# Optimization experiments

Hardware: AMD Instinct MI355X
Metric: run time of the kernel (lower is better)

The kernel has to match this reference:

```python
"""Hybrid decoder trunk: two layers of parallel head-group token mixing (Hymba style) plus a squared-ReLU MLP.

Each layer:
  h   = RMSNorm(x)
  P   = h @ w_in      single combined input projection; its columns are partitioned into
        [conv B | conv C | conv h | ret q | ret k | ret v | ret gate | mla c_q | mla c_kv | mla k_rope]
  A   = B * dwconv3(C * h_conv)                       short gated causal convolution, 256 channels
  Rt  = swish(g) * GroupRMS(chunkwise retention)      4 heads, per-head decay gamma_h
  M   = multi-head latent attention (low-rank q / kv, decoupled rotary key, QK-norm), 8 heads
  x   = x + concat(A, Rt, M) @ w_out                  single output projection
  x   = x + relu(RMSNorm(x) @ w_mlp_in)^2 @ w_mlp_out
16 learned meta tokens are prepended before layer 1 (positions 0..15) and dropped at the end.

Inputs:  x (BATCH, SEQ, D_MODEL) float32 and per-layer parameters stacked on a leading DEPTH axis.
Output:  (BATCH, SEQ, D_MODEL).
"""
import math
import jax, jax.numpy as jnp
from jax import lax

D_MODEL = 1024
BATCH = 32
SEQ = 2048
DEPTH = 2

N_META = 16
CHUNK = 128
Q_BLOCK = 128
CONV_W = 256
CONV_K = 3
RET_HEADS = 4
RET_DK = 64
RET_DV = 64
MLA_HEADS = 8
MLA_NOPE = 64
MLA_ROPE = 32
MLA_V = 64
MLA_QK = MLA_NOPE + MLA_ROPE
Q_LORA = 256
KV_LORA = 128
MIX_OUT = CONV_W + RET_HEADS * RET_DV + MLA_HEADS * MLA_V
D_FF = 4 * D_MODEL
ROPE_BASE = 10000.0
NORM_EPS = 1e-6
IN_SIZES = (CONV_W, CONV_W, CONV_W,
            RET_HEADS * RET_DK, RET_HEADS * RET_DK, RET_HEADS * RET_DV, RET_HEADS * RET_DV,
            Q_LORA, KV_LORA, MLA_ROPE)
D_IN = sum(IN_SIZES)


def rms_norm(x, g):
    xf = x.astype(jnp.float32)
    y = xf * lax.rsqrt(jnp.mean(jnp.square(xf), axis=-1, keepdims=True) + NORM_EPS)
    return (y * g.astype(jnp.float32)).astype(x.dtype)


def rope_tables(n_pos, dim, dtype):
    inv = 1.0 / (ROPE_BASE ** (jnp.arange(0, dim, 2, dtype=jnp.float32) / dim))
    ang = jnp.arange(n_pos, dtype=jnp.float32)[:, None] * inv[None, :]
    return jnp.cos(ang).astype(dtype), jnp.sin(ang).astype(dtype)


def apply_rope(x, cos, sin):
    x1, x2 = jnp.split(x, 2, axis=-1)
    c = cos[None, :, None, :]
    s = sin[None, :, None, :]
    return jnp.concatenate([x1 * c - x2 * s, x2 * c + x1 * s], axis=-1)


def causal_dwconv(u, w):
    return lax.conv_general_dilated(
        u, w[:, None, :].astype(u.dtype), window_strides=(1,), padding=[(CONV_K - 1, 0)],
        dimension_numbers=('NWC', 'WIO', 'NWC'), feature_group_count=u.shape[-1])


def chunkwise_retention(q, k, v):
    B, T, H, dk = q.shape
    dv = v.shape[-1]
    pad = CHUNK - N_META
    f32 = jnp.float32
    padw = ((0, 0), (pad, 0), (0, 0), (0, 0))
    qp = jnp.pad(q.astype(f32), padw)
    kp = jnp.pad(k.astype(f32), padw)
    vp = jnp.pad(v.astype(f32), padw)
    n = (T + pad) // CHUNK

    def to_chunks(a):
        return a.reshape(B, n, CHUNK, H, a.shape[-1]).transpose(1, 0, 3, 2, 4)

    log_g = jnp.log1p(-jnp.exp2(-5.0 - jnp.arange(H, dtype=f32)))
    idx = jnp.arange(CHUNK, dtype=f32)
    diff = idx[:, None] - idx[None, :]
    decay = jnp.where(diff >= 0, jnp.exp(jnp.maximum(diff, 0.0)[None] * log_g[:, None, None]), 0.0)
    xi = jnp.exp((idx[None, :] + 1.0) * log_g[:, None])[..., None]
    zeta = jnp.exp((CHUNK - 1.0 - idx[None, :]) * log_g[:, None])[..., None]
    chunk_decay = jnp.exp(CHUNK * log_g)[:, None, None]

    def step(state, xs):
        qc, kc, vc = xs
        scores = jnp.einsum('bhid,bhjd->bhij', qc, kc) * decay
        inner = jnp.einsum('bhij,bhje->bhie', scores, vc)
        cross = jnp.einsum('bhid,bhde->bhie', qc, state) * xi
        new_state = chunk_decay * state + jnp.einsum('bhjd,bhje->bhde', kc * zeta, vc)
        return new_state, inner + cross

    state0 = jnp.zeros((B, H, dk, dv), f32)
    _, out = lax.scan(step, state0, (to_chunks(qp), to_chunks(kp), to_chunks(vp)))
    out = out.transpose(1, 0, 3, 2, 4).reshape(B, n * CHUNK, H, dv)[:, pad:]
    return out.astype(q.dtype)


def block_causal_attention(q, k, v):
    T = q.shape[1]
    scale = 1.0 / math.sqrt(q.shape[-1])
    bounds = [(0, N_META)] + [(s, min(s + Q_BLOCK, T)) for s in range(N_META, T, Q_BLOCK)]
    outs = []
    for s, e in bounds:
        qb, kb, vb = q[:, s:e], k[:, :e], v[:, :e]
        logits = jnp.einsum('bqhd,bkhd->bhqk', qb, kb).astype(jnp.float32) * scale
        mask = jnp.arange(e)[None, :] <= jnp.arange(s, e)[:, None]
        p = jax.nn.softmax(jnp.where(mask, logits, -jnp.inf), axis=-1).astype(vb.dtype)
        outs.append(jnp.einsum('bhqk,bkhd->bqhd', p, vb))
    return jnp.concatenate(outs, axis=1)


def hybrid_layer(x, cos_r, sin_r, cos_m, sin_m, attn_norm_g, w_in, conv_w, ret_gn_g,
                 q_norm_g, w_uq, kv_norm_g, w_ukv, q_head_norm_g, k_head_norm_g, w_out,
                 mlp_norm_g, w_mlp_in, w_mlp_out):
    B, T, _ = x.shape
    h = rms_norm(x, attn_norm_g)
    proj = h @ w_in
    offs = []
    acc = 0
    for sz in IN_SIZES[:-1]:
        acc += sz
        offs.append(acc)
    cb, cc, ch, rq, rk, rv, rg, cq, ckv, kr = jnp.split(proj, offs, axis=-1)

    y_conv = cb * causal_dwconv(cc * ch, conv_w)

    q_r = apply_rope(rq.reshape(B, T, RET_HEADS, RET_DK), cos_r, sin_r)
    k_r = apply_rope(rk.reshape(B, T, RET_HEADS, RET_DK), cos_r, sin_r) * (RET_DK ** -0.5)
    v_r = rv.reshape(B, T, RET_HEADS, RET_DV)
    o_r = rms_norm(chunkwise_retention(q_r, k_r, v_r), ret_gn_g)
    y_ret = jax.nn.silu(rg) * o_r.reshape(B, T, RET_HEADS * RET_DV)

    q_m = (rms_norm(cq, q_norm_g) @ w_uq).reshape(B, T, MLA_HEADS, MLA_QK)
    kv = (rms_norm(ckv, kv_norm_g) @ w_ukv).reshape(B, T, MLA_HEADS, MLA_NOPE + MLA_V)
    k_nope, v_m = kv[..., :MLA_NOPE], kv[..., MLA_NOPE:]
    k_rope = jnp.broadcast_to(kr[:, :, None, :], (B, T, MLA_HEADS, MLA_ROPE))
    k_m = jnp.concatenate([k_nope, k_rope], axis=-1)
    q_m = rms_norm(q_m, q_head_norm_g)
    k_m = rms_norm(k_m, k_head_norm_g)
    q_m = jnp.concatenate([q_m[..., :MLA_NOPE], apply_rope(q_m[..., MLA_NOPE:], cos_m, sin_m)], axis=-1)
    k_m = jnp.concatenate([k_m[..., :MLA_NOPE], apply_rope(k_m[..., MLA_NOPE:], cos_m, sin_m)], axis=-1)
    y_mla = block_causal_attention(q_m, k_m, v_m).reshape(B, T, MLA_HEADS * MLA_V)

    x = x + jnp.concatenate([y_conv, y_ret, y_mla], axis=-1) @ w_out

    u = rms_norm(x, mlp_norm_g) @ w_mlp_in
    return x + jnp.square(jax.nn.relu(u)) @ w_mlp_out


def setup_inputs(seed: int = 0) -> dict:
    key = jax.random.key(seed)
    ks = jax.random.split(key, 16)
    nrm = jax.random.normal

    def gain(k, shape):
        return 1.0 + 0.02 * nrm(k, shape, jnp.float32)

    return {
        "x": nrm(ks[0], (BATCH, SEQ, D_MODEL), jnp.float32),
        "meta_tokens": nrm(ks[1], (N_META, D_MODEL), jnp.float32),
        "attn_norm_g": gain(ks[2], (DEPTH, D_MODEL)),
        "w_in": nrm(ks[3], (DEPTH, D_MODEL, D_IN), jnp.float32) * D_MODEL ** -0.5,
        "conv_w": nrm(ks[4], (DEPTH, CONV_K, CONV_W), jnp.float32) * CONV_K ** -0.5,
        "ret_gn_g": gain(ks[5], (DEPTH, RET_HEADS, RET_DV)),
        "q_norm_g": gain(ks[6], (DEPTH, Q_LORA)),
        "w_uq": nrm(ks[7], (DEPTH, Q_LORA, MLA_HEADS * MLA_QK), jnp.float32) * Q_LORA ** -0.5,
        "kv_norm_g": gain(ks[8], (DEPTH, KV_LORA)),
        "w_ukv": nrm(ks[9], (DEPTH, KV_LORA, MLA_HEADS * (MLA_NOPE + MLA_V)), jnp.float32) * KV_LORA ** -0.5,
        "q_head_norm_g": gain(ks[10], (DEPTH, MLA_QK)),
        "k_head_norm_g": gain(ks[11], (DEPTH, MLA_QK)),
        "w_out": nrm(ks[12], (DEPTH, MIX_OUT, D_MODEL), jnp.float32) * MIX_OUT ** -0.5,
        "mlp_norm_g": gain(ks[13], (DEPTH, D_MODEL)),
        "w_mlp_in": nrm(ks[14], (DEPTH, D_MODEL, D_FF), jnp.float32) * D_MODEL ** -0.5,
        "w_mlp_out": nrm(ks[15], (DEPTH, D_FF, D_MODEL), jnp.float32) * D_FF ** -0.5,
    }


def reference(x, meta_tokens, attn_norm_g, w_in, conv_w, ret_gn_g, q_norm_g, w_uq, kv_norm_g,
              w_ukv, q_head_norm_g, k_head_norm_g, w_out, mlp_norm_g, w_mlp_in, w_mlp_out):
    B = x.shape[0]
    meta = jnp.broadcast_to(meta_tokens.astype(x.dtype)[None], (B, N_META, D_MODEL))
    h = jnp.concatenate([meta, x], axis=1)
    T = h.shape[1]
    cos_r, sin_r = rope_tables(T, RET_DK, h.dtype)
    cos_m, sin_m = rope_tables(T, MLA_ROPE, h.dtype)
    for l in range(DEPTH):
        h = hybrid_layer(h, cos_r, sin_r, cos_m, sin_m, attn_norm_g[l], w_in[l], conv_w[l],
                         ret_gn_g[l], q_norm_g[l], w_uq[l], kv_norm_g[l], w_ukv[l],
                         q_head_norm_g[l], k_head_norm_g[l], w_out[l], mlp_norm_g[l],
                         w_mlp_in[l], w_mlp_out[l])
    return h[:, N_META:]
```

## Files before the change

### kernel.hip

```cpp
#include <hip/hip_runtime.h>
#include <hip/hip_cooperative_groups.h>
#include <cstdio>
#include <cstdint>
#include <cmath>
namespace cg = cooperative_groups;
#ifndef MK_MULTI
#define MK_MULTI 0
#endif
namespace pg8 {
#define PG8_LAS __attribute__((address_space(3)))
typedef unsigned short bf16_t;
typedef short bf16x8 __attribute__((ext_vector_type(8)));
typedef float f32x4 __attribute__((ext_vector_type(4)));
typedef unsigned u32x4 __attribute__((ext_vector_type(4)));
typedef unsigned u32x2 __attribute__((ext_vector_type(2)));
constexpr int BM = 256, BK = 64, HALF = 128, HTB = HALF * BK * 2  , STAGE_BYTES = 8 * HTB, NXCD = 8, WGM = 8;

__host__ __device__ __forceinline__ int lds_byte(int r, int c) { const int st = (r >> 4) * 2 + (c >> 5), rr = r & 15, cc = c & 31, ob = rr * 64 + cc * 2; return st * 1024 + (ob ^ (((ob >> 9) & 1) << 5)); }
__host__ __device__ __forceinline__ void stage_rc(int b, int& R, int& C) { const int st = b / 1024, sb = b % 1024, swz = sb ^ (((sb >> 9) & 1) << 5); R = (st >> 1) * 16 + swz / 64; C = (st & 1) * 32 + (swz % 64) / 2; }
__host__ __device__ __forceinline__ int perm32(int rho) { const int n = rho >> 4, i = rho & 15; return 8 * (i >> 2) + 4 * n + (i & 3); }

__device__ __forceinline__ int opaque_tid() { int t = threadIdx.x; asm volatile("" : "+v"(t)); return t; }
struct Unit { int pm, pn; };
struct Gemm { const bf16_t* A; const bf16_t* Bt; int M, N, K, lda; };
// ... 36 lines not shown
                        *(u32x4*)(rowp + bj * HALF) = w; }
                    if (sstile) { part += __shfl_xor(part, 16); part += __shfl_xor(part, 32); if (fq == 0) (sstile == 1 ? ssq : sskv)[(size_t)row * 4 + wc] = part; }
                }
        } else {
            const int col0 = u.pn * BM + wc * 32 + 4 * fq; const bool toout = mode == 3;
#pragma unroll
            for (int ai = 0; ai < 2; ++ai)
#pragma unroll
                for (int m = 0; m < 4; ++m) { const int r = u.pm * BM + ai * HALF + wr * 64 + m * 16 + fr; const float* xp = xin + (size_t)r * 1024 + col0;
                    float* op = (toout ? out : X) + (size_t)r * 1024 + col0; const bool wr_ok = true;
                    bf16_t* bp = xb + (size_t)r * 1024 + col0; float part = 0.f;
#pragma unroll
                    for (int bj = 0; bj < 2; ++bj)
#pragma unroll
                        for (int n = 0; n < 2; ++n) { const f32x4 v = *(const f32x4*)(xp + bj * HALF + n * 16) + acc[ai][bj][m][n]; if (wr_ok) *(f32x4*)(op + bj * HALF + n * 16) = v;
                            if (!toout) { part += (v[0] * v[0] + v[1] * v[1]) + (v[2] * v[2] + v[3] * v[3]); u32x2 w; w.x = cvt_pk_bf16(v[0], v[1]); w.y = cvt_pk_bf16(v[2], v[3]); *(u32x2*)(bp + bj * HALF + n * 16) = w; } }
                    if (!toout) { part += __shfl_xor(part, 16); part += __shfl_xor(part, 32); if (fq == 0) ssx[(size_t)r * 16 + u.pn * 4 + wc] = part; }
                    asm volatile("" ::: "memory"); }
        }
    }
};

template <class Epi, class Sched, bool ALIGN_EPI = false, bool SP2 = false>
__device__ __forceinline__ void gemm_phase(PG8_LAS unsigned char* lds, const Gemm g, const Sched& S, const Epi& E) {
    const int tid = opaque_tid(), wid = __builtin_amdgcn_readfirstlane(tid >> 6), lane = tid & 63, wr = wid >> 2, wc = wid & 3, fr = lane & 15, fq = lane >> 4;
    const int K = g.K, nt = K / BK;
    unsigned voffA[2], voffB[2];
#pragma unroll
    for (int i = 0; i < 2; ++i) { int R, C; stage_rc(tid * 16 + i * 8192, R, C); const int Rb = E.perm ? ((R & ~31) + perm32(R & 31)) : R;
        voffA[i] = (unsigned)(R * g.lda + C) * 2u; voffB[i] = (unsigned)(Rb * K + C) * 2u; }
    const size_t kstep = (size_t)(BK * 2);
    const size_t hstepA = (size_t)HALF * g.lda * 2, hstepB = (size_t)HALF * K * 2;
    const size_t tstepA = 2 * hstepA, tstepB = 2 * hstepB;
    const unsigned ldsw = (unsigned)wid * 1024u;
    const int aoff = lds_byte(wr * 64 + fr, fq * 8), boff = lds_byte(wc * 32 + fr, fq * 8);
#define PG8_SA(b, h) (((b) * 2 + (h)) * HTB)
#define PG8_SB(b, h) ((4 + (b) * 2 + (h)) * HTB)
#define PG8_STAGE(bufoff, gbase, voff) do { _Pragma("unroll") for (int _i = 0; _i < 2; ++_i) \
        __builtin_amdgcn_global_load_lds((const unsigned*)((const char*)(gbase) + (voff)[_i]), (PG8_LAS unsigned*)(lds + (bufoff) + ldsw + _i * 8192), 16, 0, 0); } while (0)
#define PG8_LDA(dst, b, h) do { _Pragma("unroll") for (int m = 0; m < 4; ++m) _Pragma("unroll") for (int k = 0; k < 2; ++k) dst[m][k] = *(const PG8_LAS bf16x8*)(lds + PG8_SA(b, h) + aoff + m * 2048 + k * 1024); } while (0)
#define PG8_LDB(dst, b, h) do { _Pragma("unroll") for (int n = 0; n < 2; ++n) _Pragma("unroll") for (int k = 0; k < 2; ++k) dst[n][k] = *(const PG8_LAS bf16x8*)(lds + PG8_SB(b, h) + boff + n * 2048 + k * 1024); } while (0)
#define PG8_MMA(ai, bj, At, Bt) do { __builtin_amdgcn_s_setprio(1); _Pragma("unroll") for (int m = 0; m < 4; ++m) _Pragma("unroll") for (int n = 0; n < 2; ++n) _Pragma("unroll") for (int k = 0; k < 2; ++k) \
        acc[ai][bj][m][n] = __builtin_amdgcn_mfma_f32_16x16x32_bf16(Bt[n][k], At[m][k], acc[ai][bj][m][n], 0, 0, 0); __builtin_amdgcn_s_setprio(0); } while (0)
#define PG8_WAIT_V(n) asm volatile("s_waitcnt vmcnt(" #n ")" ::: "memory")
#define PG8_WAIT_L(n) asm volatile("s_waitcnt lgkmcnt(" #n ")" ::: "memory")
#define PG8_BAR __builtin_amdgcn_s_barrier()
#define PG8_SCHED __builtin_amdgcn_sched_barrier(0)
    Unit cur, nxt; int ui = 0;
// ... 115 lines not shown
              WS_KV + (size_t)M * 1024 * 2 <= WS_SSX && WS_H + (size_t)M * DFF * 2 <= WS_SSX && WS_SSX + (size_t)M * 64 <= WS_SSQ && WS_SSQ + (size_t)M * 16 <= WS_SSKV && WS_SSKV + (size_t)M * 16 <= WS_END, "d_ws map");
constexpr int NWAVES = 8, LDS_BYTES = 147456;

__device__ __forceinline__ unsigned f2bf(float f) { unsigned u = __builtin_bit_cast(unsigned, f); return (u + 0x7fffu + ((u >> 16) & 1u)) >> 16; }
__device__ __forceinline__ unsigned pk2(float lo, float hi) { return f2bf(lo) | (f2bf(hi) << 16); }
__device__ __forceinline__ float bflo(unsigned w) { return __uint_as_float(w << 16); }
__device__ __forceinline__ float bfhi(unsigned w) { return __uint_as_float(w & 0xffff0000u); }
__device__ __forceinline__ float bf1(bf16 h) { return __uint_as_float((unsigned)h << 16); }
__device__ __forceinline__ float wave_sum(float v) {
#pragma unroll
    for (int o = 1; o < 64; o <<= 1) v += __shfl_xor(v, o);
    return v;
}
__device__ __forceinline__ float half_sum(float v) {
#pragma unroll
    for (int o = 1; o < 32; o <<= 1) v += __shfl_xor(v, o);
    return v;
}

namespace att {
typedef float f32x2_t __attribute__((ext_vector_type(2))); typedef __bf16 bf16x2_t __attribute__((ext_vector_type(2)));
__device__ __forceinline__ unsigned cvtpk(float lo, float hi) { f32x2_t v = {lo, hi}; bf16x2_t b = __builtin_convertvector(v, bf16x2_t); return __builtin_bit_cast(unsigned, b); }
constexpr int VP = 144;
template <int DQK, bool SM>
__device__ __forceinline__ void unit(LAS unsigned char* lds, const bf16* Q, int ldq, const bf16* K, int ldk, const bf16* V, int ldv, bf16* O, int ldo,
                                     const bf16* G, int ldg, const float* gain, float lg2, int b, int q0, int qend) {
    constexpr int KP = DQK * 2 + 16, CH = DQK / 8, ND = DQK / 16, KB = 64 * KP, VB = 64 * VP;
    const int tid = pg8::opaque_tid(), lane = tid & 63, wid = __builtin_amdgcn_readfirstlane(tid >> 6), r32 = lane & 31, hi = lane >> 5;
    LAS unsigned char* Kb = lds; LAS unsigned char* Vb = lds + 2 * KB;
    const int q0w = q0 + 32 * wid, tq = q0w + r32;
    const bool wact = q0w < qend;
    bf16x8 qr[ND];
    const int qrow = rowof(b, tq < TT ? tq : TT - 1);
    { const bf16* qp = Q + (size_t)qrow * ldq + 8 * hi;
#pragma unroll
      for (int d0 = 0; d0 < ND; ++d0) qr[d0] = *(const bf16x8*)(qp + 16 * d0); }
    const int ntiles = (qend - 1) / 64 + 1;
    const int kkey0 = tid / CH, kch0 = tid % CH, kkey1 = (tid + 512) / CH, kch1 = (tid + 512) % CH;
    const bool has2 = (64 * CH > 512) && (tid + 512 < 64 * CH);
    const int vkey = tid & 63, vch = tid >> 6;
    const int pr32 = (r32 & 0x13) | ((r32 & 4) << 1) | ((r32 & 8) >> 1);
    u32x4 kreg0, kreg1 = {0u, 0u, 0u, 0u}, vreg;
#define ATT_LOAD(j) do { int r0_ = 64 * (j) + kkey0; r0_ = r0_ < TT ? r0_ : TT - 1; kreg0 = *(const u32x4*)(K + (size_t)rowof(b, r0_) * ldk + 8 * kch0); \
        if (has2) { int r1_ = 64 * (j) + kkey1; r1_ = r1_ < TT ? r1_ : TT - 1; kreg1 = *(const u32x4*)(K + (size_t)rowof(b, r1_) * ldk + 8 * kch1); } \
        int rv_ = 64 * (j) + vkey; rv_ = rv_ < TT ? rv_ : TT - 1; vreg = *(const u32x4*)(V + (size_t)rowof(b, rv_) * ldv + 8 * vch); } while (0)
#define ATT_STORE(buf) do { *(LAS u32x4*)(Kb + (buf) * KB + kkey0 * KP + 16 * kch0) = kreg0; if (has2) *(LAS u32x4*)(Kb + (buf) * KB + kkey1 * KP + 16 * kch1) = kreg1; \
        LAS unsigned char* vd_ = Vb + (buf) * VB + (8 * vch) * VP + 2 * vkey; \
        _Pragma("unroll") for (int i_ = 0; i_ < 8; ++i_) { const unsigned w_ = vreg[i_ >> 1]; *(LAS unsigned short*)(vd_ + i_ * VP) = (unsigned short)((i_ & 1) ? (w_ >> 16) : (w_ & 0xffffu)); } } while (0)
    f32x16 o0, o1;
#pragma unroll
    for (int r = 0; r < 16; ++r) { o0[r] = 0.f; o1[r] = 0.f; }
    float m_run = -INFINITY, l_run = 0.f;
    ATT_LOAD(0); ATT_STORE(0); __syncthreads();
    for (int j = 0; j < ntiles; ++j) {
        const int buf = j & 1;
        if (j + 1 < ntiles) ATT_LOAD(j + 1);
        if (wact && 64 * j <= q0w + 31) {
            const LAS unsigned char* kb = Kb + buf * KB + pr32 * KP + 16 * hi;
            f32x16 s0, s1;
#pragma unroll
            for (int r = 0; r < 16; ++r) { s0[r] = 0.f; s1[r] = 0.f; }
#pragma unroll
            for (int d0 = 0; d0 < ND; ++d0) {
                const bf16x8 k0 = *(const LAS bf16x8*)(kb + 32 * d0), k1 = *(const LAS bf16x8*)(kb + 32 * KP + 32 * d0);
                s0 = __builtin_amdgcn_mfma_f32_32x32x16_bf16(k0, qr[d0], s0, 0, 0, 0);
                s1 = __builtin_amdgcn_mfma_f32_32x32x16_bf16(k1, qr[d0], s1, 0, 0, 0);
            }
            const int kbase = 64 * j + 8 * hi;
            if (SM) {
                if (64 * j + 63 > q0w) {
#pragma unroll
                    for (int r = 0; r < 16; ++r) { const int kk = kbase + 16 * (r >> 3) + (r & 7); if (kk > tq) s0[r] = -INFINITY; if (kk + 32 > tq) s1[r] = -INFINITY; }
                }
                float mx = fmaxf(s0[0], s1[0]);
#pragma unroll
                for (int r = 1; r < 16; ++r) mx = fmaxf(mx, fmaxf(s0[r], s1[r]));
                mx = fmaxf(mx, __shfl_xor(mx, 32));
                const float mn = fmaxf(m_run, mx), alpha = __builtin_amdgcn_exp2f(m_run - mn); m_run = mn;
                float ps = 0.f;
#pragma unroll
                for (int r = 0; r < 16; ++r) { s0[r] = __builtin_amdgcn_exp2f(s0[r] - mn); s1[r] = __builtin_amdgcn_exp2f(s1[r] - mn); ps += s0[r] + s1[r]; }
                l_run = l_run * alpha + ps;
#pragma unroll
                for (int r = 0; r < 16; ++r) { o0[r] *= alpha; o1[r] *= alpha; }
            } else {
                const int dk0 = tq - kbase;
#pragma unroll
                for (int r = 0; r < 16; ++r) { const int dk = dk0 - (16 * (r >> 3) + (r & 7));
                    const float w0 = dk >= 0 ? __builtin_amdgcn_exp2f(lg2 * (float)dk) : 0.f, w1 = dk >= 32 ? __builtin_amdgcn_exp2f(lg2 * (float)(dk - 32)) : 0.f;
                    s0[r] *= w0; s1[r] *= w1; }
            }
            u32x4 pw[4];
#pragma unroll
            for (int ks = 0; ks < 2; ++ks) {
                pw[ks] = (u32x4){cvtpk(s0[8 * ks], s0[8 * ks + 1]), cvtpk(s0[8 * ks + 2], s0[8 * ks + 3]), cvtpk(s0[8 * ks + 4], s0[8 * ks + 5]), cvtpk(s0[8 * ks + 6], s0[8 * ks + 7])};
                pw[2 + ks] = (u32x4){cvtpk(s1[8 * ks], s1[8 * ks + 1]), cvtpk(s1[8 * ks + 2], s1[8 * ks + 3]), cvtpk(s1[8 * ks + 4], s1[8 * ks + 5]), cvtpk(s1[8 * ks + 6], s1[8 * ks + 7])};
            }
            const LAS unsigned char* vb = Vb + buf * VB + r32 * VP + 16 * hi;
#pragma unroll
            for (int ks = 0; ks < 4; ++ks) {
                const bf16x8 v0 = *(const LAS bf16x8*)(vb + 32 * ks), v1 = *(const LAS bf16x8*)(vb + 32 * VP + 32 * ks);
                const bf16x8 pf = __builtin_bit_cast(bf16x8, pw[ks]);
                o0 = __builtin_amdgcn_mfma_f32_32x32x16_bf16(v0, pf, o0, 0, 0, 0);
                o1 = __builtin_amdgcn_mfma_f32_32x32x16_bf16(v1, pf, o1, 0, 0, 0);
            }
        }
        if (j + 1 < ntiles) ATT_STORE(buf ^ 1);
        __syncthreads();
    }
#undef ATT_LOAD
#undef ATT_STORE
    if (wact) {
        if (SM) {
            const float l = l_run + __shfl_xor(l_run, 32), inv = 1.f / l;
            if (tq < qend) { bf16* op = O + (size_t)qrow * ldo + 4 * hi;
#pragma unroll
                for (int g = 0; g < 4; ++g) {
                    u32x2 a, b; a.x = cvtpk(o0[4 * g] * inv, o0[4 * g + 1] * inv); a.y = cvtpk(o0[4 * g + 2] * inv, o0[4 * g + 3] * inv);
                    b.x = cvtpk(o1[4 * g] * inv, o1[4 * g + 1] * inv); b.y = cvtpk(o1[4 * g + 2] * inv, o1[4 * g + 3] * inv);
                    *(u32x2*)(op + 8 * g) = a; *(u32x2*)(op + 32 + 8 * g) = b; } }
        } else {
            float ss = 0.f;
#pragma unroll
            for (int r = 0; r < 16; ++r) ss += o0[r] * o0[r] + o1[r] * o1[r];
            ss += __shfl_xor(ss, 32);
            const float rs = 1.0f / sqrtf(ss * (1.f / 64.f) + EPS);
            if (tq < qend) { bf16* op = O + (size_t)qrow * ldo + 4 * hi; const bf16* gp = G + (size_t)qrow * ldg + 4 * hi; const float* gn = gain + 4 * hi;
#pragma unroll
                for (int g = 0; g < 4; ++g) {
#pragma unroll
                    for (int db = 0; db < 2; ++db) {
                        const u32x2 gw = *(const u32x2*)(gp + 32 * db + 8 * g); const f32x4 ga = *(const f32x4*)(gn + 32 * db + 8 * g);
                        float gv[4] = {bflo(gw.x), bfhi(gw.x), bflo(gw.y), bfhi(gw.y)}; float y[4];
#pragma unroll
                        for (int e = 0; e < 4; ++e) { const float ov = db ? o1[4 * g + e] : o0[4 * g + e]; const float sg = gv[e] / (1.f + __expf(-gv[e])); y[e] = ov * rs * ga[e] * sg; }
                        u32x2 w; w.x = cvtpk(y[0], y[1]); w.y = cvtpk(y[2], y[3]); *(u32x2*)(op + 32 * db + 8 * g) = w; } } }
        }
    }
}
}

struct Args { const float* in[16]; float* out; unsigned char* ws; int ph_lo, ph_hi; };
typedef const __attribute__((address_space(4))) Args* KArgsP;
#define RT   ((f32x2*)(ws + WS_RT))
#define MT   ((f32x2*)(ws + WS_MT))
#define WIN  ((bf16*)(ws + WS_WIN))
#define WUQ  ((bf16*)(ws + WS_WUQ))
#define WUKV ((bf16*)(ws + WS_WUKV))
// ... 57 lines not shown
            const u32x4 w = *(const u32x4*)(Bt + (size_t)n * K + 8 * c);
            float wf[8];
#pragma unroll
            for (int e = 0; e < 4; ++e) { wf[2 * e] = bflo(w[e]); wf[2 * e + 1] = bfhi(w[e]); }
#pragma unroll
            for (int r = 0; r < 16; ++r) { const u32x4 a = *(const u32x4*)(A + (size_t)r * lda + 8 * c);
#pragma unroll
                for (int e = 0; e < 4; ++e) { const float a0 = bflo(a[e]), a1 = bfhi(a[e]); acc[r] += a0 * wf[2 * e] + a1 * wf[2 * e + 1]; ssa[r] += a0 * a0 + a1 * a1; } }
        }
        float mine = 0.f, myss = 0.f;
#pragma unroll
        for (int r = 0; r < 16; ++r) { const float s = wave_sum(acc[r]), q = E.need_rs ? wave_sum(ssa[r]) : 0.f; if (lane == r) { mine = s; myss = q; } }
        if (lane < 16) { const int r = lane;
            if (E.mode < 2) { float v = mine * (E.need_rs ? 1.0f / sqrtf(myss * (1.f / 1024.f) + EPS) : 1.f); if (E.mode == 1) { v = fmaxf(v, 0.f); v = v * v; } E.O[(size_t)(MR0 + r) * E.ldc + n] = (bf16)f2bf(v); }
            else { const float x = E.xin[(size_t)r * DM + n] + mine; E.X[(size_t)(MR0 + r) * DM + n] = x; E.xb[(size_t)(MR0 + r) * DM + n] = (bf16)f2bf(x); } }
    }
}

__global__ void __launch_bounds__(NWAVES * 64, 2) hybrid_fwd(Args args) {
    extern __shared__ __attribute__((aligned(16))) unsigned char lds_raw[];
    LAS unsigned char* lds = (LAS unsigned char*)lds_raw;
    cg::grid_group grid = cg::this_grid();
    const int G = gridDim.x, NGW = G * NWAVES;
    const int lo = args.ph_lo, hi = args.ph_hi;
    for (int ph = lo; ph < hi; ++ph) {
        KArgsP ap = (KArgsP)__builtin_amdgcn_kernarg_segment_ptr(); asm volatile("" : "+s"(ap));
        unsigned char* const ws = ap->ws;
        const int tid = pg8::opaque_tid(), lane = tid & 63, wave = __builtin_amdgcn_readfirstlane(tid >> 6), gw = blockIdx.x * NWAVES + wave;
        const int l = ph == 0 ? 0 : (ph - 1) / NPP, k = ph == 0 ? -1 : (ph - 1) % NPP;
        if (k == -1) {
            LAS float* scr = (LAS float*)(lds + wave * 16384);
            constexpr int I_IN = 16 * 69, I_UQ = 4 * 24, I_UKV = 2 * 32, I_O = 16 * 32, I_1 = 16 * 128, I_2 = 64 * 32, I_L = I_IN + I_UQ + I_UKV + I_O + I_1 + I_2;
            for (int it = gw; it < DEPTH * I_L; it += NGW) {
                const int ll = it / I_L; int r = it - ll * I_L;
                if (r < I_IN) { p0_transpose_item(ap->in[I_WIN] + (size_t)ll * DM * DIN, ap->in[I_ANG] + ll * DM, DM, DIN, WIN + (size_t)ll * DINP * DM, scr, r, lane); continue; } r -= I_IN;
                if (r < I_UQ) { p0_transpose_item(ap->in[I_WUQ] + (size_t)ll * 256 * 768, ap->in[I_QNG] + ll * 256, 256, 768, WUQ + (size_t)ll * 768 * 256, scr, r, lane); continue; } r -= I_UQ;
                if (r < I_UKV) { p0_transpose_item(ap->in[I_WUKV] + (size_t)ll * 128 * 1024, ap->in[I_KVNG] + ll * 128, 128, 1024, WUKV + (size_t)ll * 1024 * 128, scr, r, lane); continue; } r -= I_UKV;
                if (r < I_O) { p0_transpose_item(ap->in[I_WOUT] + (size_t)ll * DM * DM, nullptr, DM, DM, WOUT + (size_t)ll * DM * DM, scr, r, lane); continue; } r -= I_O;
                if (r < I_1) { p0_transpose_item(ap->in[I_W1] + (size_t)ll * DM * DFF, ap->in[I_MLPG] + ll * DM, DM, DFF, W1 + (size_t)ll * DFF * DM, scr, r, lane); continue; } r -= I_1;
                p0_transpose_item(ap->in[I_W2] + (size_t)ll * DFF * DM, nullptr, DFF, DM, W2 + (size_t)ll * DM * DFF, scr, r, lane);
            }
            for (int it = gw; it < DEPTH * (DINP - DIN); it += NGW) {
                const int ll = it / (DINP - DIN), r = DIN + it % (DINP - DIN); u32x4* p = (u32x4*)(WIN + ((size_t)ll * DINP + r) * DM) + lane;
                p[0] = (u32x4){0u, 0u, 0u, 0u}; p[64] = (u32x4){0u, 0u, 0u, 0u};
            }
            for (int e = blockIdx.x * 512 + tid; e < TT * 32; e += G * 512) { const int t = e >> 5, i = e & 31; const float inv = exp2f(-13.287712379549449f * (float)(2 * i) * (1.f / 64.f)); RT[e] = cossin((float)t * inv); }
            for (int e = blockIdx.x * 512 + tid; e < TT * 16; e += G * 512) { const int t = e >> 4, i = e & 15; const float inv = exp2f(-13.287712379549449f * (float)(2 * i) * (1.f / 32.f)); MT[e] = cossin((float)t * inv); }
            for (int m = gw; m < MV; m += NGW) {
                const float* src = m >= MR0 ? ap->in[I_META] + (size_t)(m - MR0) * DM : ap->in[I_X] + (size_t)m * DM;
                row_prep(src, m >= MR0 ? XF + (size_t)m * DM : nullptr, XN + (size_t)m * DM, SSX + (size_t)m * 16, lane); }
        } else if (k == 0 || k == 1 || k == 4 || k == 5 || k == 6) {
            const int ng = k == 1 ? 2 : 1;
            for (int gi = 0; gi < ng; ++gi) {
                pg8::Gemm g; pg8::EpiAny E; E.xin = (l == 0 && k == 4) ? ap->in[I_X] : XF; E.X = XF; E.out = ap->out; E.O = nullptr; E.ldc = 0; E.xb = nullptr; E.ssx = SSX; E.rs_src = nullptr; E.ssq = nullptr; E.sskv = nullptr;
                EpiMeta Em; Em.need_rs = 0; Em.O = nullptr; Em.ldc = 0; Em.xin = (l == 0 && k == 4) ? ap->in[I_META] : XF + (size_t)MR0 * DM; Em.X = XF; Em.xb = nullptr;
                if (k == 0)      { g = pg8::Gemm{XN, WIN + (size_t)l * DINP * DM, MREAL, DINP, DM, DM}; E.mode = 0; E.perm = 1; E.O = PROJ; E.ldc = DINP; E.rs_src = SSX; E.ssq = SSQ; E.sskv = SSKV; Em.need_rs = 1; }
                else if (k == 1 && gi == 0) { g = pg8::Gemm{PROJ + C_CQ, WUQ + (size_t)l * 768 * 256, MREAL, 768, 256, DINP}; E.mode = 0; E.perm = 1; E.O = QRAW; E.ldc = 768; }
                else if (k == 1) { g = pg8::Gemm{PROJ + C_CKV, WUKV + (size_t)l * 1024 * 128, MREAL, 1024, 128, DINP}; E.mode = 0; E.perm = 1; E.O = KVR; E.ldc = 1024; }
                else if (k == 4) { g = pg8::Gemm{MIX, WOUT + (size_t)l * DM * DM, MREAL, DM, DM, DM}; E.mode = 2; E.perm = 0; E.xb = XB2; }
                else if (k == 5) { g = pg8::Gemm{XB2, W1 + (size_t)l * DFF * DM, MREAL, DFF, DM, DM}; E.mode = 1; E.perm = 1; E.O = HB; E.ldc = DFF; E.rs_src = SSX; Em.need_rs = 1; }
                else             { g = pg8::Gemm{HB, W2 + (size_t)l * DM * DFF, MREAL, DM, DFF, DFF}; E.mode = (l == DEPTH - 1) ? 3 : 2; E.perm = 0; E.xb = XN; }
                Em.mode = E.mode; Em.O = E.O; Em.ldc = E.ldc; Em.xb = E.xb;
                pg8::StaticOrder S; S.init(MREAL, g.N, G, (int)blockIdx.x);
                pg8::gemm_phase<pg8::EpiAny, pg8::StaticOrder, true, true>(lds, g, S, E);
                if (E.mode != 3) meta_gemm(g.A + (size_t)MR0 * g.lda, g.lda, g.Bt, g.N, g.K, Em, gw, NGW, lane);
            }
            if (k == 1) {
                const float* cw = ap->in[I_CONVW] + l * 3 * 256;
                for (int it = blockIdx.x * 512 + tid; it < MV * 32; it += G * 512) {
                    const int m = it >> 5, c = (it & 31) * 8; const int t = m >= MR0 ? m - MR0 : (m & (SEQ - 1)) + NMETA; const bf16* pr = PROJ + (size_t)m * DINP;
                    const u32x4 cbv = *(const u32x4*)(pr + C_CB + c); float a[8];
#pragma unroll
                    for (int e = 0; e < 8; ++e) a[e] = 0.f;
#pragma unroll
                    for (int j = 0; j < 3; ++j) { const int tj = t - 2 + j; if (tj >= 0) { const int mj = (m >= MR0 || tj >= NMETA) ? m - (2 - j) : MR0 + tj;
                            const bf16* p2 = PROJ + (size_t)mj * DINP; const u32x4 ccv = *(const u32x4*)(p2 + C_CC + c), chv = *(const u32x4*)(p2 + C_CH + c);
                            const f32x4 w0 = *(const f32x4*)(cw + j * 256 + c), w1 = *(const f32x4*)(cw + j * 256 + c + 4);
#pragma unroll
                            for (int e = 0; e < 4; ++e) { const float wl = e < 2 ? w0[2 * e] : w1[2 * e - 4], wh = e < 2 ? w0[2 * e + 1] : w1[2 * e - 3];
                                a[2 * e] += wl * (bflo(ccv[e]) * bflo(chv[e])); a[2 * e + 1] += wh * (bfhi(ccv[e]) * bfhi(chv[e])); } } }
                    u32x4 o;
#pragma unroll
                    for (int e = 0; e < 4; ++e) o[e] = att::cvtpk(bflo(cbv[e]) * a[2 * e], bfhi(cbv[e]) * a[2 * e + 1]);
                    *(u32x4*)(MIX + (size_t)m * DM + c) = o;
                }
                for (int it = blockIdx.x * 512 + tid; it < MV * 32; it += G * 512) {
                    const int m = it >> 5, j = it & 31, w = j >> 4, h = (j >> 2) & 3, i0 = (j & 3) * 8; const int t = m >= MR0 ? m - MR0 : (m & (SEQ - 1)) + NMETA;
// ... 55 lines not shown
                  const float rs = 1.0f / sqrtf((s_kv * s_kv * ssn + ssr) * (1.f / 96.f) + EPS), rn = rs * s_kv;
#pragma unroll
                  for (int c = 0; c < 8; ++c) { u32x4 o;
#pragma unroll
                      for (int e = 0; e < 4; ++e) o[e] = att::cvtpk(bflo(w[c][e]) * rn * kg[8 * c + 2 * e], bfhi(w[c][e]) * rn * kg[8 * c + 2 * e + 1]);
                      *(u32x4*)(ko + 8 * c) = o; }
#pragma unroll
                  for (int cc = 0; cc < 2; ++cc) { u32x4 o1, o2;
#pragma unroll
                      for (int e = 0; e < 4; ++e) { const int i = 8 * cc + 2 * e; const f32x4 c4 = mt[4 * cc + e];
                          const float a0 = bflo(r[cc][e]) * rs * kg[64 + i], a1 = bfhi(r[cc][e]) * rs * kg[64 + i + 1], b0 = bflo(r[2 + cc][e]) * rs * kg[80 + i], b1 = bfhi(r[2 + cc][e]) * rs * kg[80 + i + 1];
                          o1[e] = att::cvtpk(a0 * c4.x - b0 * c4.y, a1 * c4.z - b1 * c4.w); o2[e] = att::cvtpk(b0 * c4.x + a0 * c4.y, b1 * c4.z + a1 * c4.w); }
                      *(u32x4*)(ko + 64 + 8 * cc) = o1; *(u32x4*)(ko + 80 + 8 * cc) = o2; }
#pragma unroll
                  for (int c = 0; c < 8; ++c) { const u32x4 v = *(const u32x4*)(kn + 64 + 8 * c); u32x4 o;
#pragma unroll
                      for (int e = 0; e < 4; ++e) o[e] = att::cvtpk(bflo(v[e]) * s_kv, bfhi(v[e]) * s_kv);
                      *(u32x4*)(kn + 64 + 8 * c) = o; } }
            }
        } else {
            for (int item = blockIdx.x; item < 524; item += G) {
                if (item < 256 || (item >= 512 && item < 520)) { const bool meta = item >= 512; const int b = meta ? 0 : item >> 3, h = item & 7;
                    const bf16* Qp = QRAW + 96 * h; const bf16* Kp = PROJ + 96 * h; const bf16* Vp = KVR + 128 * h + 64; bf16* Op = MIX + 512 + 64 * h;
                    if (meta) att::unit<96, true>(lds, Qp, 768, Kp, DINP, Vp, 1024, Op, DM, nullptr, 0, nullptr, 0.f, b, 0, 16);
                    else for (int blk = 8; blk >= 1; --blk) { const int q0 = 16 + 256 * (blk - 1);
                        att::unit<96, true>(lds, Qp, 768, Kp, DINP, Vp, 1024, Op, DM, nullptr, 0, nullptr, 0.f, b, q0, q0 + 256); }
                } else { const bool meta = item >= 520; const int it = item - 256, bh = it >> 1, hf = it & 1, b = meta ? 0 : bh >> 2, h = meta ? item - 520 : bh & 3;
                    const bf16* Pp = PROJ + 64 * h; bf16* Op = MIX + 256 + 64 * h; const float* gn = ap->in[I_RETG] + l * 256 + 64 * h;
                    const float lg2 = log2f(1.0f - exp2f(-5.0f - (float)h)); const unsigned bm = hf ? 0x0CCu : 0x132u;
                    if (meta) att::unit<64, false>(lds, Pp + C_RQ, DINP, Pp + C_RK, DINP, Pp + C_RV, DINP, Op, DM, Pp + C_RG, DINP, gn, lg2, b, 0, 16);
                    else for (int blk = 8; blk >= 1; --blk) { if (!((bm >> blk) & 1u)) continue; const int q0 = 16 + 256 * (blk - 1);
                        att::unit<64, false>(lds, Pp + C_RQ, DINP, Pp + C_RK, DINP, Pp + C_RV, DINP, Op, DM, Pp + C_RG, DINP, gn, lg2, b, q0, q0 + 256); }
                }
            }
        }
        if (ph + 1 < hi) grid.sync();
    }
}

extern "C" void kernel_launch(void* const* d_in, const int* in_sizes, int n_in, void* d_out, int out_size, void* d_ws, size_t ws_size, hipStream_t stream) {
    static int grid = 0;
    if (grid == 0) {
        if (n_in != 16 || out_size != MREAL * DM || ws_size < WS_END) { fprintf(stderr, "kernel_launch: unexpected shapes (n_in %d, out %d, ws %zu)\n", n_in, out_size, ws_size); grid = -1; return; }
        int dev = 0, cus = 0, per_cu = 0;
        if (hipGetDevice(&dev) != hipSuccess || hipDeviceGetAttribute(&cus, hipDeviceAttributeMultiprocessorCount, dev) != hipSuccess) { grid = -1; return; }
        if (hipFuncSetAttribute((const void*)hybrid_fwd, hipFuncAttributeMaxDynamicSharedMemorySize, LDS_BYTES) != hipSuccess) { fprintf(stderr, "kernel_launch: hipFuncSetAttribute failed\n"); grid = -1; return; }
        if (hipOccupancyMaxActiveBlocksPerMultiprocessor(&per_cu, (const void*)hybrid_fwd, NWAVES * 64, LDS_BYTES) != hipSuccess || per_cu < 1) { fprintf(stderr, "kernel_launch: occupancy query says %d\n", per_cu); per_cu = 1; }
        (void)hipGetLastError();
        grid = cus;
    }
    if (grid < 0) return;
    Args a{};
    for (int i = 0; i < 16; ++i) a.in[i] = (const float*)d_in[i];
    a.out = (float*)d_out; a.ws = (unsigned char*)d_ws;
#if MK_MULTI
// ... 9 lines not shown
```

Before: 5.623 ms.

## Software-pipeline attention tiles with triple-buffered LDS and factored retention decay

The attention/retention unit moves from double to triple-buffered K/V tiles in LDS, prefetching two tiles ahead. The QK^T MFMA for the next tile is issued while softmax or decay and PV run on the current one, and causal masking is applied only on diagonal tiles. Retention decay weights are factored into a per-row exponential times precomputed per-register constants, replacing per-element exp2. Cross-half reductions use permlane32_swap instead of shuffles, and thread ids are computed once and passed in. The cost is more LDS and registers, which may reduce occupancy or cause spills.

```diff
diff --git a/kernel.hip b/kernel.hip
--- a/kernel.hip
+++ b/kernel.hip
@@ -82,8 +82,9 @@
 };
 
 template <class Epi, class Sched, bool ALIGN_EPI = false, bool SP2 = false>
-__device__ __forceinline__ void gemm_phase(PG8_LAS unsigned char* lds, const Gemm g, const Sched& S, const Epi& E) {
-    const int tid = opaque_tid(), wid = __builtin_amdgcn_readfirstlane(tid >> 6), lane = tid & 63, wr = wid >> 2, wc = wid & 3, fr = lane & 15, fq = lane >> 4;
+__device__ __forceinline__ void gemm_phase(PG8_LAS unsigned char* lds, const Gemm g, const Sched& S, const Epi& E, const int tid_in) {
+    int tid_o = tid_in; asm volatile("" : "+v"(tid_o));
+    const int tid = tid_o, wid = __builtin_amdgcn_readfirstlane(tid >> 6), lane = tid & 63, wr = wid >> 2, wc = wid & 3, fr = lane & 15, fq = lane >> 4;
     const int K = g.K, nt = K / BK;
     unsigned voffA[2], voffB[2];
 #pragma unroll
@@ -245,12 +246,14 @@
 typedef float f32x2_t __attribute__((ext_vector_type(2))); typedef __bf16 bf16x2_t __attribute__((ext_vector_type(2)));
 __device__ __forceinline__ unsigned cvtpk(float lo, float hi) { f32x2_t v = {lo, hi}; bf16x2_t b = __builtin_convertvector(v, bf16x2_t); return __builtin_bit_cast(unsigned, b); }
 constexpr int VP = 144;
+__device__ __forceinline__ float xhalf_max(float v) { auto rr = __builtin_amdgcn_permlane32_swap(__float_as_uint(v), __float_as_uint(v), false, false); return fmaxf(__uint_as_float(rr[0]), __uint_as_float(rr[1])); }
+__device__ __forceinline__ float xhalf_sum(float v) { auto rr = __builtin_amdgcn_permlane32_swap(__float_as_uint(v), __float_as_uint(v), false, false); return __uint_as_float(rr[0]) + __uint_as_float(rr[1]); }
 template <int DQK, bool SM>
 __device__ __forceinline__ void unit(LAS unsigned char* lds, const bf16* Q, int ldq, const bf16* K, int ldk, const bf16* V, int ldv, bf16* O, int ldo,
-                                     const bf16* G, int ldg, const float* gain, float lg2, int b, int q0, int qend) {
-    constexpr int KP = DQK * 2 + 16, CH = DQK / 8, ND = DQK / 16, KB = 64 * KP, VB = 64 * VP;
-    const int tid = pg8::opaque_tid(), lane = tid & 63, wid = __builtin_amdgcn_readfirstlane(tid >> 6), r32 = lane & 31, hi = lane >> 5;
-    LAS unsigned char* Kb = lds; LAS unsigned char* Vb = lds + 2 * KB;
+                                     const bf16* G, int ldg, const float* gain, float lg2, int b, int q0, int qend, const int tid_in) {
+    constexpr int KP = DQK * 2 + 16, CH = DQK / 8, ND = DQK / 16, KB = 64 * KP, VB = 64 * VP, SB = KB + VB;
+    int tid_o = tid_in; asm volatile("" : "+v"(tid_o));
+    const int tid = tid_o, lane = tid & 63, wid = __builtin_amdgcn_readfirstlane(tid >> 6), r32 = lane & 31, hi = lane >> 5;
     const int q0w = q0 + 32 * wid, tq = q0w + r32;
     const bool wact = q0w < qend;
     bf16x8 qr[ND];
@@ -259,94 +262,100 @@
 #pragma unroll
       for (int d0 = 0; d0 < ND; ++d0) qr[d0] = *(const bf16x8*)(qp + 16 * d0); }
     const int ntiles = (qend - 1) / 64 + 1;
+    const int nw = wact ? ((q0w + 31) / 64 + 1 < ntiles ? (q0w + 31) / 64 + 1 : ntiles) : 0;
+    const int nfull = (q0w + 1) / 64;
     const int kkey0 = tid / CH, kch0 = tid % CH, kkey1 = (tid + 512) / CH, kch1 = (tid + 512) % CH;
     const bool has2 = (64 * CH > 512) && (tid + 512 < 64 * CH);
     const int vkey = tid & 63, vch = tid >> 6;
     const int pr32 = (r32 & 0x13) | ((r32 & 4) << 1) | ((r32 & 8) >> 1);
+    const int koff = pr32 * KP + 16 * hi, voff = KB + r32 * VP + 16 * hi;
     u32x4 kreg0, kreg1 = {0u, 0u, 0u, 0u}, vreg;
 #define ATT_LOAD(j) do { int r0_ = 64 * (j) + kkey0; r0_ = r0_ < TT ? r0_ : TT - 1; kreg0 = *(const u32x4*)(K + (size_t)rowof(b, r0_) * ldk + 8 * kch0); \
         if (has2) { int r1_ = 64 * (j) + kkey1; r1_ = r1_ < TT ? r1_ : TT - 1; kreg1 = *(const u32x4*)(K + (size_t)rowof(b, r1_) * ldk + 8 * kch1); } \
         int rv_ = 64 * (j) + vkey; rv_ = rv_ < TT ? rv_ : TT - 1; vreg = *(const u32x4*)(V + (size_t)rowof(b, rv_) * ldv + 8 * vch); } while (0)
-#define ATT_STORE(buf) do { *(LAS u32x4*)(Kb + (buf) * KB + kkey0 * KP + 16 * kch0) = kreg0; if (has2) *(LAS u32x4*)(Kb + (buf) * KB + kkey1 * KP + 16 * kch1) = kreg1; \
-        LAS unsigned char* vd_ = Vb + (buf) * VB + (8 * vch) * VP + 2 * vkey; \
+#define ATT_STORE(so) do { *(LAS u32x4*)(lds + (so) + kkey0 * KP + 16 * kch0) = kreg0; if (has2) *(LAS u32x4*)(lds + (so) + kkey1 * KP + 16 * kch1) = kreg1; \
+        LAS unsigned char* vd_ = lds + (so) + KB + (8 * vch) * VP + 2 * vkey; \
         _Pragma("unroll") for (int i_ = 0; i_ < 8; ++i_) { const unsigned w_ = vreg[i_ >> 1]; *(LAS unsigned short*)(vd_ + i_ * VP) = (unsigned short)((i_ & 1) ? (w_ >> 16) : (w_ & 0xffffu)); } } while (0)
-    f32x16 o0, o1;
-#pragma unroll
-    for (int r = 0; r < 16; ++r) { o0[r] = 0.f; o1[r] = 0.f; }
+#define ATT_KREAD(so) do { const LAS unsigned char* kb_ = lds + (so) + koff; \
+        _Pragma("unroll") for (int d0 = 0; d0 < ND; ++d0) { kf0[d0] = *(const LAS bf16x8*)(kb_ + 32 * d0); kf1[d0] = *(const LAS bf16x8*)(kb_ + 32 * KP + 32 * d0); } } while (0)
+#define ATT_VREAD(so) do { const LAS unsigned char* vb_ = lds + (so) + voff; \
+        _Pragma("unroll") for (int ks = 0; ks < 4; ++ks) { vf0[ks] = *(const LAS bf16x8*)(vb_ + 32 * ks); vf1[ks] = *(const LAS bf16x8*)(vb_ + 32 * VP + 32 * ks); } } while (0)
+#define ATT_QKM(S0, S1) do { \
+        _Pragma("unroll") for (int r_ = 0; r_ < 16; ++r_) { S0[r_] = 0.f; S1[r_] = 0.f; } \
+        _Pragma("unroll") for (int d0 = 0; d0 < ND; ++d0) { \
+            S0 = __builtin_amdgcn_mfma_f32_32x32x16_bf16(kf0[d0], qr[d0], S0, 0, 0, 0); S1 = __builtin_amdgcn_mfma_f32_32x32x16_bf16(kf1[d0], qr[d0], S1, 0, 0, 0); } } while (0)
+#define ATT_TILE(j, so, MASK) do { const int kbase_ = 64 * (j) + 8 * hi; \
+        if (SM) { \
+            if (MASK) { _Pragma("unroll") for (int r = 0; r < 16; ++r) { const int kk = kbase_ + 16 * (r >> 3) + (r & 7); if (kk > tq) s0[r] = -INFINITY; if (kk + 32 > tq) s1[r] = -INFINITY; } } \
+            float mx = fmaxf(s0[0], s1[0]); \
+            _Pragma("unroll") for (int r = 1; r < 16; ++r) mx = fmaxf(mx, fmaxf(s0[r], s1[r])); \
+            mx = xhalf_max(mx); \
+            const float mn = fmaxf(m_run, mx), alpha = __builtin_amdgcn_exp2f(m_run - mn); m_run = mn; \
+            float ps = 0.f; \
+            _Pragma("unroll") for (int r = 0; r < 16; ++r) { s0[r] = __builtin_amdgcn_exp2f(s0[r] - mn); s1[r] = __builtin_amdgcn_exp2f(s1[r] - mn); ps += s0[r] + s1[r]; } \
+            l_run = l_run * alpha + ps; \
+            _Pragma("unroll") for (int r = 0; r < 16; ++r) { o0[r] *= alpha; o1[r] *= alpha; } \
+        } else { \
+            const float rf0 = __builtin_amdgcn_exp2f(lg2 * (float)(tq - kbase_)), rf1 = rf0 * c32; \
+            _Pragma("unroll") for (int r = 0; r < 16; ++r) { s0[r] = (s0[r] * cfac[r]) * rf0; s1[r] = (s1[r] * cfac[r]) * rf1; } \
+            if (MASK) { _Pragma("unroll") for (int r = 0; r < 16; ++r) { const int kk = kbase_ + 16 * (r >> 3) + (r & 7); if (kk > tq) s0[r] = 0.f; if (kk + 32 > tq) s1[r] = 0.f; } } \
+        } \
+        u32x4 pw[4]; \
+        _Pragma("unroll") for (int ks = 0; ks < 2; ++ks) { \
+            pw[ks] = (u32x4){cvtpk(s0[8 * ks], s0[8 * ks + 1]), cvtpk(s0[8 * ks + 2], s0[8 * ks + 3]), cvtpk(s0[8 * ks + 4], s0[8 * ks + 5]), cvtpk(s0[8 * ks + 6], s0[8 * ks + 7])}; \
+            pw[2 + ks] = (u32x4){cvtpk(s1[8 * ks], s1[8 * ks + 1]), cvtpk(s1[8 * ks + 2], s1[8 * ks + 3]), cvtpk(s1[8 * ks + 4], s1[8 * ks + 5]), cvtpk(s1[8 * ks + 6], s1[8 * ks + 7])}; } \
+        _Pragma("unroll") for (int ks = 0; ks < 4; ++ks) { const bf16x8 pf_ = __builtin_bit_cast(bf16x8, pw[ks]); \
+            o0 = __builtin_amdgcn_mfma_f32_32x32x16_bf16(vf0[ks], pf_, o0, 0, 0, 0); o1 = __builtin_amdgcn_mfma_f32_32x32x16_bf16(vf1[ks], pf_, o1, 0, 0, 0); } } while (0)
+    f32x16 o0, o1, s0, s1, t0, t1; bf16x8 kf0[ND], kf1[ND], vf0[4], vf1[4];
+#pragma unroll
+    for (int r = 0; r < 16; ++r) { o0[r] = 0.f; o1[r] = 0.f; s0[r] = 0.f; s1[r] = 0.f; t0[r] = 0.f; t1[r] = 0.f; }
     float m_run = -INFINITY, l_run = 0.f;
-    ATT_LOAD(0); ATT_STORE(0); __syncthreads();
+    float cfac[16]; const float c32 = SM ? 0.f : __builtin_amdgcn_exp2f(-32.f * lg2);
+#pragma unroll
+    for (int r = 0; r < 16; ++r) cfac[r] = SM ? 0.f : __builtin_amdgcn_exp2f(-lg2 * (float)(16 * (r >> 3) + (r & 7)));
+    int so_c = 0, so_n = SB, so_nn = 2 * SB;
+    ATT_LOAD(0); ATT_STORE(0);
+    if (ntiles > 1) { ATT_LOAD(1); ATT_STORE(SB); }
+    __syncthreads();
+    if (nw > 0) { ATT_KREAD(0); __builtin_amdgcn_sched_barrier(0); ATT_QKM(s0, s1); }
     for (int j = 0; j < ntiles; ++j) {
-        const int buf = j & 1;
-        if (j + 1 < ntiles) ATT_LOAD(j + 1);
-        if (wact && 64 * j <= q0w + 31) {
-            const LAS unsigned char* kb = Kb + buf * KB + pr32 * KP + 16 * hi;
-            f32x16 s0, s1;
-#pragma unroll
-            for (int r = 0; r < 16; ++r) { s0[r] = 0.f; s1[r] = 0.f; }
-#pragma unroll
-            for (int d0 = 0; d0 < ND; ++d0) {
-                const bf16x8 k0 = *(const LAS bf16x8*)(kb + 32 * d0), k1 = *(const LAS bf16x8*)(kb + 32 * KP + 32 * d0);
-                s0 = __builtin_amdgcn_mfma_f32_32x32x16_bf16(k0, qr[d0], s0, 0, 0, 0);
-                s1 = __builtin_amdgcn_mfma_f32_32x32x16_bf16(k1, qr[d0], s1, 0, 0, 0);
-            }
-            const int kbase = 64 * j + 8 * hi;
-            if (SM) {
-                if (64 * j + 63 > q0w) {
-#pragma unroll
-                    for (int r = 0; r < 16; ++r) { const int kk = kbase + 16 * (r >> 3) + (r & 7); if (kk > tq) s0[r] = -INFINITY; if (kk + 32 > tq) s1[r] = -INFINITY; }
-                }
-                float mx = fmaxf(s0[0], s1[0]);
-#pragma unroll
-                for (int r = 1; r < 16; ++r) mx = fmaxf(mx, fmaxf(s0[r], s1[r]));
-                mx = fmaxf(mx, __shfl_xor(mx, 32));
-                const float mn = fmaxf(m_run, mx), alpha = __builtin_amdgcn_exp2f(m_run - mn); m_run = mn;
-                float ps = 0.f;
-#pragma unroll
-                for (int r = 0; r < 16; ++r) { s0[r] = __builtin_amdgcn_exp2f(s0[r] - mn); s1[r] = __builtin_amdgcn_exp2f(s1[r] - mn); ps += s0[r] + s1[r]; }
-                l_run = l_run * alpha + ps;
-#pragma unroll
-                for (int r = 0; r < 16; ++r) { o0[r] *= alpha; o1[r] *= alpha; }
-            } else {
-                const int dk0 = tq - kbase;
-#pragma unroll
-                for (int r = 0; r < 16; ++r) { const int dk = dk0 - (16 * (r >> 3) + (r & 7));
-                    const float w0 = dk >= 0 ? __builtin_amdgcn_exp2f(lg2 * (float)dk) : 0.f, w1 = dk >= 32 ? __builtin_amdgcn_exp2f(lg2 * (float)(dk - 32)) : 0.f;
-                    s0[r] *= w0; s1[r] *= w1; }
-            }
-            u32x4 pw[4];
-#pragma unroll
-            for (int ks = 0; ks < 2; ++ks) {
-                pw[ks] = (u32x4){cvtpk(s0[8 * ks], s0[8 * ks + 1]), cvtpk(s0[8 * ks + 2], s0[8 * ks + 3]), cvtpk(s0[8 * ks + 4], s0[8 * ks + 5]), cvtpk(s0[8 * ks + 6], s0[8 * ks + 7])};
-                pw[2 + ks] = (u32x4){cvtpk(s1[8 * ks], s1[8 * ks + 1]), cvtpk(s1[8 * ks + 2], s1[8 * ks + 3]), cvtpk(s1[8 * ks + 4], s1[8 * ks + 5]), cvtpk(s1[8 * ks + 6], s1[8 * ks + 7])};
-            }
-            const LAS unsigned char* vb = Vb + buf * VB + r32 * VP + 16 * hi;
-#pragma unroll
-            for (int ks = 0; ks < 4; ++ks) {
-                const bf16x8 v0 = *(const LAS bf16x8*)(vb + 32 * ks), v1 = *(const LAS bf16x8*)(vb + 32 * VP + 32 * ks);
-                const bf16x8 pf = __builtin_bit_cast(bf16x8, pw[ks]);
-                o0 = __builtin_amdgcn_mfma_f32_32x32x16_bf16(v0, pf, o0, 0, 0, 0);
-                o1 = __builtin_amdgcn_mfma_f32_32x32x16_bf16(v1, pf, o1, 0, 0, 0);
-            }
+        if (j + 2 < ntiles) ATT_LOAD(j + 2);
+        if (j + 1 < nw && j < nfull) {
+            ATT_KREAD(so_n); ATT_VREAD(so_c); __builtin_amdgcn_sched_barrier(0);
+            ATT_QKM(t0, t1);
+            ATT_TILE(j, so_c, false);
+#pragma unroll
+            for (int r = 0; r < 16; ++r) { s0[r] = t0[r]; s1[r] = t1[r]; }
+        } else if (j < nw) {
+            if (j + 1 < nw) { ATT_KREAD(so_n); ATT_VREAD(so_c); __builtin_amdgcn_sched_barrier(0); ATT_QKM(t0, t1); } else { ATT_VREAD(so_c); }
+            ATT_TILE(j, so_c, true);
+#pragma unroll
+            for (int r = 0; r < 16; ++r) { s0[r] = t0[r]; s1[r] = t1[r]; }
         }
-        if (j + 1 < ntiles) ATT_STORE(buf ^ 1);
+        if (j + 2 < ntiles) ATT_STORE(so_nn);
         __syncthreads();
+        { const int t_ = so_c; so_c = so_n; so_n = so_nn; so_nn = t_; }
     }
 #undef ATT_LOAD
 #undef ATT_STORE
+#undef ATT_KREAD
+#undef ATT_VREAD
+#undef ATT_QKM
+#undef ATT_TILE
     if (wact) {
         if (SM) {
-            const float l = l_run + __shfl_xor(l_run, 32), inv = 1.f / l;
+            const float l = xhalf_sum(l_run), inv = 1.f / l;
             if (tq < qend) { bf16* op = O + (size_t)qrow * ldo + 4 * hi;
 #pragma unroll
                 for (int g = 0; g < 4; ++g) {
-                    u32x2 a, b; a.x = cvtpk(o0[4 * g] * inv, o0[4 * g + 1] * inv); a.y = cvtpk(o0[4 * g + 2] * inv, o0[4 * g + 3] * inv);
-                    b.x = cvtpk(o1[4 * g] * inv, o1[4 * g + 1] * inv); b.y = cvtpk(o1[4 * g + 2] * inv, o1[4 * g + 3] * inv);
-                    *(u32x2*)(op + 8 * g) = a; *(u32x2*)(op + 32 + 8 * g) = b; } }
+                    u32x2 a, bq; a.x = cvtpk(o0[4 * g] * inv, o0[4 * g + 1] * inv); a.y = cvtpk(o0[4 * g + 2] * inv, o0[4 * g + 3] * inv);
+                    bq.x = cvtpk(o1[4 * g] * inv, o1[4 * g + 1] * inv); bq.y = cvtpk(o1[4 * g + 2] * inv, o1[4 * g + 3] * inv);
+                    *(u32x2*)(op + 8 * g) = a; *(u32x2*)(op + 32 + 8 * g) = bq; } }
         } else {
             float ss = 0.f;
 #pragma unroll
             for (int r = 0; r < 16; ++r) ss += o0[r] * o0[r] + o1[r] * o1[r];
-            ss += __shfl_xor(ss, 32);
+            ss = xhalf_sum(ss);
             const float rs = 1.0f / sqrtf(ss * (1.f / 64.f) + EPS);
             if (tq < qend) { bf16* op = O + (size_t)qrow * ldo + 4 * hi; const bf16* gp = G + (size_t)qrow * ldg + 4 * hi; const float* gn = gain + 4 * hi;
 #pragma unroll
@@ -450,11 +459,14 @@
     LAS unsigned char* lds = (LAS unsigned char*)lds_raw;
     cg::grid_group grid = cg::this_grid();
     const int G = gridDim.x, NGW = G * NWAVES;
+    const int wave_s = __builtin_amdgcn_readfirstlane((int)threadIdx.x >> 6);
     const int lo = args.ph_lo, hi = args.ph_hi;
     for (int ph = lo; ph < hi; ++ph) {
         KArgsP ap = (KArgsP)__builtin_amdgcn_kernarg_segment_ptr(); asm volatile("" : "+s"(ap));
         unsigned char* const ws = ap->ws;
-        const int tid = pg8::opaque_tid(), lane = tid & 63, wave = __builtin_amdgcn_readfirstlane(tid >> 6), gw = blockIdx.x * NWAVES + wave;
+        int wave = wave_s; asm volatile("" : "+s"(wave));
+        int lane = (int)__builtin_amdgcn_mbcnt_hi(~0u, __builtin_amdgcn_mbcnt_lo(~0u, 0u)); asm volatile("" : "+v"(lane));
+        const int tid = wave * 64 + lane, gw = blockIdx.x * NWAVES + wave;
         const int l = ph == 0 ? 0 : (ph - 1) / NPP, k = ph == 0 ? -1 : (ph - 1) % NPP;
         if (k == -1) {
             LAS float* scr = (LAS float*)(lds + wave * 16384);
@@ -490,7 +502,7 @@
                 else             { g = pg8::Gemm{HB, W2 + (size_t)l * DM * DFF, MREAL, DM, DFF, DFF}; E.mode = (l == DEPTH - 1) ? 3 : 2; E.perm = 0; E.xb = XN; }
                 Em.mode = E.mode; Em.O = E.O; Em.ldc = E.ldc; Em.xb = E.xb;
                 pg8::StaticOrder S; S.init(MREAL, g.N, G, (int)blockIdx.x);
-                pg8::gemm_phase<pg8::EpiAny, pg8::StaticOrder, true, true>(lds, g, S, E);
+                pg8::gemm_phase<pg8::EpiAny, pg8::StaticOrder, true, true>(lds, g, S, E, tid);
                 if (E.mode != 3) meta_gemm(g.A + (size_t)MR0 * g.lda, g.lda, g.Bt, g.N, g.K, Em, gw, NGW, lane);
             }
             if (k == 1) {
@@ -592,15 +604,15 @@
             for (int item = blockIdx.x; item < 524; item += G) {
                 if (item < 256 || (item >= 512 && item < 520)) { const bool meta = item >= 512; const int b = meta ? 0 : item >> 3, h = item & 7;
                     const bf16* Qp = QRAW + 96 * h; const bf16* Kp = PROJ + 96 * h; const bf16* Vp = KVR + 128 * h + 64; bf16* Op = MIX + 512 + 64 * h;
-                    if (meta) att::unit<96, true>(lds, Qp, 768, Kp, DINP, Vp, 1024, Op, DM, nullptr, 0, nullptr, 0.f, b, 0, 16);
+                    if (meta) att::unit<96, true>(lds, Qp, 768, Kp, DINP, Vp, 1024, Op, DM, nullptr, 0, nullptr, 0.f, b, 0, 16, tid);
                     else for (int blk = 8; blk >= 1; --blk) { const int q0 = 16 + 256 * (blk - 1);
-                        att::unit<96, true>(lds, Qp, 768, Kp, DINP, Vp, 1024, Op, DM, nullptr, 0, nullptr, 0.f, b, q0, q0 + 256); }
+                        att::unit<96, true>(lds, Qp, 768, Kp, DINP, Vp, 1024, Op, DM, nullptr, 0, nullptr, 0.f, b, q0, q0 + 256, tid); }
                 } else { const bool meta = item >= 520; const int it = item - 256, bh = it >> 1, hf = it & 1, b = meta ? 0 : bh >> 2, h = meta ? item - 520 : bh & 3;
                     const bf16* Pp = PROJ + 64 * h; bf16* Op = MIX + 256 + 64 * h; const float* gn = ap->in[I_RETG] + l * 256 + 64 * h;
                     const float lg2 = log2f(1.0f - exp2f(-5.0f - (float)h)); const unsigned bm = hf ? 0x0CCu : 0x132u;
-                    if (meta) att::unit<64, false>(lds, Pp + C_RQ, DINP, Pp + C_RK, DINP, Pp + C_RV, DINP, Op, DM, Pp + C_RG, DINP, gn, lg2, b, 0, 16);
+                    if (meta) att::unit<64, false>(lds, Pp + C_RQ, DINP, Pp + C_RK, DINP, Pp + C_RV, DINP, Op, DM, Pp + C_RG, DINP, gn, lg2, b, 0, 16, tid);
                     else for (int blk = 8; blk >= 1; --blk) { if (!((bm >> blk) & 1u)) continue; const int q0 = 16 + 256 * (blk - 1);
-                        att::unit<64, false>(lds, Pp + C_RQ, DINP, Pp + C_RK, DINP, Pp + C_RV, DINP, Op, DM, Pp + C_RG, DINP, gn, lg2, b, q0, q0 + 256); }
+                        att::unit<64, false>(lds, Pp + C_RQ, DINP, Pp + C_RK, DINP, Pp + C_RV, DINP, Op, DM, Pp + C_RG, DINP, gn, lg2, b, q0, q0 + 256, tid); }
                 }
             }
         }
```

Result: no change. 5.647 ms (+0.4%).
